# Performance work log

Measured on AMD Instinct MI355X. Metric: run time of the kernel, lower is better.

Reference implementation:

```python
"""Hymba-style hybrid decoder layer with parallel head groups.

Each layer: macaron half-step SwiGLU FFN -> parallel token mixing (stick-breaking
attention heads | forgetting-attention (FoX) heads with QK-norm, sharing one combined
input projection and one output projection) -> macaron half-step SwiGLU FFN.
Every sub-layer is pre-RMSNorm and adaLN-modulated (shift, scale, gate) by a
per-sequence conditioning vector c.

Inputs: x (BATCH, SEQ, D_MODEL), c (BATCH, D_MODEL), per-layer parameters stacked
on a leading DEPTH axis. Output: (BATCH, SEQ, D_MODEL).
"""
import jax
import jax.numpy as jnp
from jax import lax

D_MODEL = 1024
BATCH = 8
SEQ = 4096
DEPTH = 1

HEAD_DIM = 64
N_SB_HEADS = 8
N_FOX_HEADS = 8
SB_WIDTH = N_SB_HEADS * HEAD_DIM
FOX_WIDTH = N_FOX_HEADS * HEAD_DIM
MIX_WIDTH = SB_WIDTH + FOX_WIDTH
IN_WIDTH = 3 * SB_WIDTH + 3 * FOX_WIDTH + N_FOX_HEADS
D_FF = 2816
BLOCK_Q = 128
N_MOD = 9
EPS = 1e-6


def rms_norm(x, gain):
    xf = x.astype(jnp.float32)
    y = xf * lax.rsqrt(jnp.mean(xf * xf, axis=-1, keepdims=True) + EPS)
    return (y * gain.astype(jnp.float32)).astype(x.dtype)


def modulate(h, shift, scale):
    return h * (1 + scale[:, None, :]) + shift[:, None, :]


def swiglu(h, w_gate, w_up, w_down):
    return (jax.nn.silu(h @ w_gate) * (h @ w_up)) @ w_down


def split_heads(t, n_heads):
    b, s, _ = t.shape
    return t.reshape(b, s, n_heads, HEAD_DIM).transpose(0, 2, 1, 3)


def stick_breaking_attention(q, k, v):
    seq = q.shape[2]
    scale = HEAD_DIM ** -0.5
    outs = []
    for start in range(0, seq, BLOCK_Q):
        end = start + BLOCK_Q
        z = jnp.einsum('bhqd,bhkd->bhqk', q[:, :, start:end], k[:, :, :end]).astype(jnp.float32) * scale
        mask = jnp.arange(end)[None, :] < jnp.arange(start, end)[:, None]
        log_beta = jax.nn.log_sigmoid(z)
        log_keep = jnp.where(mask, jax.nn.log_sigmoid(-z), 0.0)
        later = lax.cumsum(log_keep, axis=3, reverse=True) - log_keep
        w = jnp.where(mask, jnp.exp(log_beta + later), 0.0)
        outs.append(jnp.einsum('bhqk,bhkd->bhqd', w.astype(v.dtype), v[:, :, :end]))
    return jnp.concatenate(outs, axis=2)


def forgetting_attention(q, k, v, log_f_cum):
    seq = q.shape[2]
    scale = HEAD_DIM ** -0.5
    outs = []
    for start in range(0, seq, BLOCK_Q):
        end = start + BLOCK_Q
        z = jnp.einsum('bhqd,bhkd->bhqk', q[:, :, start:end], k[:, :, :end]).astype(jnp.float32) * scale
        z = z + log_f_cum[:, :, start:end, None] - log_f_cum[:, :, None, :end]
        mask = jnp.arange(end)[None, :] <= jnp.arange(start, end)[:, None]
        p = jax.nn.softmax(jnp.where(mask, z, -jnp.inf), axis=-1)
        outs.append(jnp.einsum('bhqk,bhkd->bhqd', p.astype(v.dtype), v[:, :, :end]))
    return jnp.concatenate(outs, axis=2)


def hybrid_mixer(h, w_in, b_f, g_q, g_k, w_o):
    proj = h @ w_in
    splits = [SB_WIDTH, 2 * SB_WIDTH, 3 * SB_WIDTH,
              3 * SB_WIDTH + FOX_WIDTH, 3 * SB_WIDTH + 2 * FOX_WIDTH, 3 * SB_WIDTH + 3 * FOX_WIDTH]
    sb_q, sb_k, sb_v, fox_q, fox_k, fox_v, fox_f = jnp.split(proj, splits, axis=-1)
    sb_out = stick_breaking_attention(split_heads(sb_q, N_SB_HEADS), split_heads(sb_k, N_SB_HEADS),
                                      split_heads(sb_v, N_SB_HEADS))
    fq = rms_norm(split_heads(fox_q, N_FOX_HEADS), g_q[None, :, None, :])
    fk = rms_norm(split_heads(fox_k, N_FOX_HEADS), g_k[None, :, None, :])
    log_f = jax.nn.log_sigmoid((fox_f + b_f).astype(jnp.float32))
    log_f_cum = jnp.cumsum(log_f, axis=1).transpose(0, 2, 1)
    fox_out = forgetting_attention(fq, fk, split_heads(fox_v, N_FOX_HEADS), log_f_cum)
    heads = jnp.concatenate([sb_out, fox_out], axis=1)
    b, _, s, _ = heads.shape
    return heads.transpose(0, 2, 1, 3).reshape(b, s, MIX_WIDTH) @ w_o


def setup_inputs(seed: int = 0) -> dict:
    key = jax.random.key(seed)
    ks = jax.random.split(key, 20)
    nrm = jax.random.normal
    d_s = D_MODEL ** -0.5
    return {
        'x': nrm(ks[0], (BATCH, SEQ, D_MODEL), jnp.float32),
        'c': nrm(ks[1], (BATCH, D_MODEL), jnp.float32),
        'w_mod': nrm(ks[2], (DEPTH, D_MODEL, N_MOD * D_MODEL), jnp.float32) * (0.1 * d_s),
        'b_mod': nrm(ks[3], (DEPTH, N_MOD * D_MODEL), jnp.float32) * 0.01,
        'g_ffn1': 1.0 + 0.02 * nrm(ks[4], (DEPTH, D_MODEL), jnp.float32),
        'w1_gate': nrm(ks[5], (DEPTH, D_MODEL, D_FF), jnp.float32) * d_s,
        'w1_up': nrm(ks[6], (DEPTH, D_MODEL, D_FF), jnp.float32) * d_s,
        'w1_down': nrm(ks[7], (DEPTH, D_FF, D_MODEL), jnp.float32) * D_FF ** -0.5,
        'g_mix': 1.0 + 0.02 * nrm(ks[8], (DEPTH, D_MODEL), jnp.float32),
        'w_in': nrm(ks[9], (DEPTH, D_MODEL, IN_WIDTH), jnp.float32) * d_s,
        'b_f': jax.random.uniform(ks[10], (DEPTH, N_FOX_HEADS), jnp.float32, 1.0, 4.0),
        'g_q': 1.0 + 0.02 * nrm(ks[11], (DEPTH, N_FOX_HEADS, HEAD_DIM), jnp.float32),
        'g_k': 1.0 + 0.02 * nrm(ks[12], (DEPTH, N_FOX_HEADS, HEAD_DIM), jnp.float32),
        'w_o': nrm(ks[13], (DEPTH, MIX_WIDTH, D_MODEL), jnp.float32) * MIX_WIDTH ** -0.5,
        'g_ffn2': 1.0 + 0.02 * nrm(ks[14], (DEPTH, D_MODEL), jnp.float32),
        'w2_gate': nrm(ks[15], (DEPTH, D_MODEL, D_FF), jnp.float32) * d_s,
        'w2_up': nrm(ks[16], (DEPTH, D_MODEL, D_FF), jnp.float32) * d_s,
        'w2_down': nrm(ks[17], (DEPTH, D_FF, D_MODEL), jnp.float32) * D_FF ** -0.5,
    }


def reference(x, c, w_mod, b_mod, g_ffn1, w1_gate, w1_up, w1_down, g_mix, w_in, b_f, g_q, g_k,
              w_o, g_ffn2, w2_gate, w2_up, w2_down):
    c_act = jax.nn.silu(c)
    for l in range(DEPTH):
        mod = c_act @ w_mod[l] + b_mod[l]
        sh1, sc1, ga1, sh2, sc2, ga2, sh3, sc3, ga3 = jnp.split(mod, N_MOD, axis=-1)
        h = modulate(rms_norm(x, g_ffn1[l]), sh1, sc1)
        x = x + 0.5 * (1 + ga1[:, None, :]) * swiglu(h, w1_gate[l], w1_up[l], w1_down[l])
        h = modulate(rms_norm(x, g_mix[l]), sh2, sc2)
        x = x + (1 + ga2[:, None, :]) * hybrid_mixer(h, w_in[l], b_f[l], g_q[l], g_k[l], w_o[l])
        h = modulate(rms_norm(x, g_ffn2[l]), sh3, sc3)
        x = x + 0.5 * (1 + ga3[:, None, :]) * swiglu(h, w2_gate[l], w2_up[l], w2_down[l])
    return x
```

## Files before the change

### kernel.hip

```cpp
#include <hip/hip_runtime.h>
#include <hip/hip_cooperative_groups.h>
#include <hip/hip_bf16.h>
#include <cstdio>
#include <cstdint>
#include <cmath>
namespace cg = cooperative_groups;
namespace pg8 {
#define PG8_LAS __attribute__((address_space(3)))
typedef unsigned short bf16_t;
typedef short bf16x8 __attribute__((ext_vector_type(8)));
typedef float f32x4 __attribute__((ext_vector_type(4)));
typedef unsigned u32x4 __attribute__((ext_vector_type(4)));
constexpr int BM = 256, BK = 64, HALF = 128, HTB = HALF * BK * 2  , STAGE_BYTES = 8 * HTB, NXCD = 8, WGM = 8;

__host__ __device__ __forceinline__ int lds_byte(int r, int c) { const int st = (r >> 4) * 2 + (c >> 5), rr = r & 15, cc = c & 31, ob = rr * 64 + cc * 2; return st * 1024 + (ob ^ (((ob >> 9) & 1) << 5)); }
__host__ __device__ __forceinline__ void stage_rc(int b, int& R, int& C) { const int st = b / 1024, sb = b % 1024, swz = sb ^ (((sb >> 9) & 1) << 5); R = (st >> 1) * 16 + swz / 64; C = (st & 1) * 32 + (swz % 64) / 2; }
__host__ __device__ __forceinline__ int perm32(int rho) { const int n = rho >> 4, i = rho & 15; return 8 * (i >> 2) + 4 * n + (i & 3); }

struct Unit { int pm, pn; };
struct Gemm { const bf16_t* A; const bf16_t* Bt; int M, N, K; };

struct StaticOrder {
    int nM, nN, nwg, G, c;
    __host__ __device__ void init(int M, int N, int G_, int c_) { nM = M / BM; nN = N / BM; nwg = nM * nN; G = G_; c = c_; }
    __host__ __device__ bool next(int i, Unit& u) const {
        const long L = (long)i * G + c; if (L >= nwg) return false;
        int wgid = (int)L; { const int q = nwg / NXCD, r = nwg % NXCD, xcd = wgid % NXCD, off = wgid / NXCD; wgid = (xcd < r ? xcd * (q + 1) : r * (q + 1) + (xcd - r) * q) + off; }
        const int nig = WGM * nN, gid = wgid / nig, fm = gid * WGM, gsz = (nM - fm) < WGM ? (nM - fm) : WGM;
        u.pm = fm + ((wgid % nig) % gsz); u.pn = (wgid % nig) / gsz; return true;
    }
    __device__ __forceinline__ void a_ready(const Unit&) const {}
    __device__ __forceinline__ void done(const Unit&) const {}
};

__device__ __forceinline__ unsigned cvt_pk_bf16(float lo, float hi) { unsigned r; asm volatile("v_cvt_pk_bf16_f32 %0, %1, %2" : "=v"(r) : "v"(lo), "v"(hi)); return r; }
typedef float f32x2 __attribute__((ext_vector_type(2)));
typedef unsigned u32x2 __attribute__((ext_vector_type(2)));
__device__ __forceinline__ float fast_rcp(float x) { return __builtin_amdgcn_rcpf(x); }
__device__ __forceinline__ float fast_exp2(float x) { return __builtin_amdgcn_exp2f(x); }
struct EpiSwiGLU {
    static constexpr bool PERM = true, AFTER_DRAIN = false;
    bf16_t* O; int ldc;
    __device__ __forceinline__ void operator()(const f32x4 (&acc)[2][2][4][2], const Unit& u, int wr, int wc, int fr, int fq) const {
        const int row0 = u.pm * BM + wr * 64 + fr; const int col0 = u.pn * HALF + wc * 32 + 8 * fq;
#pragma unroll
        for (int ai = 0; ai < 2; ++ai)
#pragma unroll
            for (int m = 0; m < 4; ++m) {
                bf16_t* rowp = O + (size_t)(row0 + ai * HALF + m * 16) * ldc + col0;
                float r[8];
#pragma unroll
                for (int n = 0; n < 2; ++n)
#pragma unroll
                    for (int e = 0; e < 4; ++e) { const float g = acc[ai][0][m][n][e], up = acc[ai][1][m][n][e];
                        const float s = g * fast_rcp(1.0f + fast_exp2(g * -1.4426950408889634f)); r[n * 4 + e] = s * up; }
                u32x4 w; w.x = cvt_pk_bf16(r[0], r[1]); w.y = cvt_pk_bf16(r[2], r[3]); w.z = cvt_pk_bf16(r[4], r[5]); w.w = cvt_pk_bf16(r[6], r[7]);
                *(u32x4*)rowp = w;
            }
    }
};
__device__ __forceinline__ f32x4 bf2f_lo(u32x2 w) { return (f32x4){__uint_as_float(w.x << 16), __uint_as_float(w.x & 0xffff0000u), __uint_as_float(w.y << 16), __uint_as_float(w.y & 0xffff0000u)}; }
template <bool BIN, bool BOUT> struct EpiResid {
    static constexpr bool PERM = true, AFTER_DRAIN = false;
    const void* base; void* out; const float* gate; float mul;
    __device__ __forceinline__ void operator()(const f32x4 (&acc)[2][2][4][2], const Unit& u, int wr, int wc, int fr, int fq) const {
        const int row0 = u.pm * BM + wr * 64 + fr; const int col0 = u.pn * BM + wc * 32 + 8 * fq;
        const float* grow = gate + (size_t)(u.pm >> 4) * 9216 + col0;
        f32x4 gv[2][2];
#pragma unroll
        for (int bj = 0; bj < 2; ++bj)
#pragma unroll
            for (int n = 0; n < 2; ++n) { const f32x4 g = *(const f32x4*)(grow + bj * HALF + 4 * n); gv[bj][n] = (g + 1.0f) * mul; }
        f32x4 (&ac)[2][2][4][2] = const_cast<f32x4 (&)[2][2][4][2]>(acc);
#pragma unroll
        for (int ai = 0; ai < 2; ++ai)
#pragma unroll
            for (int bj = 0; bj < 2; ++bj)
#pragma unroll
                for (int m = 0; m < 4; ++m)
#pragma unroll
                    for (int n = 0; n < 2; ++n) ac[ai][bj][m][n] = ac[ai][bj][m][n] * gv[bj][n];
        asm volatile("" ::: "memory");
        const unsigned lane_el = (unsigned)((wr * 64 + fr) * 1024 + wc * 32 + 8 * fq);
        const size_t tile_el = (size_t)u.pm * BM * 1024 + (size_t)u.pn * BM;
        const char* bb = (const char*)base + tile_el * (BIN ? 2 : 4); char* ob = (char*)out + tile_el * (BOUT ? 2 : 4);
        const unsigned lb = lane_el * (BIN ? 2u : 4u), lo_ = lane_el * (BOUT ? 2u : 4u);
#define RG_EL(ai, m, bj) ((size_t)(((ai) * HALF + (m) * 16) * 1024 + (bj) * HALF))
        if (BIN) {
            u32x4 bw[2][4][2];
#pragma unroll
            for (int ai = 0; ai < 2; ++ai)
#pragma unroll
                for (int m = 0; m < 4; ++m)
#pragma unroll
                    for (int bj = 0; bj < 2; ++bj) bw[ai][m][bj] = *(const u32x4*)(bb + RG_EL(ai, m, bj) * 2 + lb);
            asm volatile("" ::: "memory");
#pragma unroll
            for (int ai = 0; ai < 2; ++ai)
#pragma unroll
                for (int m = 0; m < 4; ++m)
#pragma unroll
                    for (int bj = 0; bj < 2; ++bj) { const u32x4 w_ = bw[ai][m][bj]; const f32x4 b0 = bf2f_lo((u32x2){w_.x, w_.y}), b1 = bf2f_lo((u32x2){w_.z, w_.w});
                        const f32x4 o0 = b0 + ac[ai][bj][m][0], o1 = b1 + ac[ai][bj][m][1];
                        if (BOUT) { u32x4 w; w.x = cvt_pk_bf16(o0[0], o0[1]); w.y = cvt_pk_bf16(o0[2], o0[3]); w.z = cvt_pk_bf16(o1[0], o1[1]); w.w = cvt_pk_bf16(o1[2], o1[3]); *(u32x4*)(ob + RG_EL(ai, m, bj) * 2 + lo_) = w; }
                        else { *(f32x4*)(ob + RG_EL(ai, m, bj) * 4 + lo_) = o0; *(f32x4*)(ob + RG_EL(ai, m, bj) * 4 + lo_ + 16) = o1; } }
        } else {
#pragma unroll
            for (int ai = 0; ai < 2; ++ai) {
                f32x4 bf_[4][2][2];
#pragma unroll
                for (int m = 0; m < 4; ++m)
#pragma unroll
                    for (int bj = 0; bj < 2; ++bj) { const char* bp = bb + RG_EL(ai, m, bj) * 4 + lb; bf_[m][bj][0] = *(const f32x4*)bp; bf_[m][bj][1] = *(const f32x4*)(bp + 16); }
                asm volatile("" ::: "memory");
#pragma unroll
                for (int m = 0; m < 4; ++m)
#pragma unroll
                    for (int bj = 0; bj < 2; ++bj) { const f32x4 o0 = bf_[m][bj][0] + ac[ai][bj][m][0], o1 = bf_[m][bj][1] + ac[ai][bj][m][1];
                        if (BOUT) { u32x4 w; w.x = cvt_pk_bf16(o0[0], o0[1]); w.y = cvt_pk_bf16(o0[2], o0[3]); w.z = cvt_pk_bf16(o1[0], o1[1]); w.w = cvt_pk_bf16(o1[2], o1[3]); *(u32x4*)(ob + RG_EL(ai, m, bj) * 2 + lo_) = w; }
                        else { *(f32x4*)(ob + RG_EL(ai, m, bj) * 4 + lo_) = o0; *(f32x4*)(ob + RG_EL(ai, m, bj) * 4 + lo_ + 16) = o1; } }
                asm volatile("" ::: "memory");
            }
        }
#undef RG_EL
    }
};
struct EpiQKV {
    static constexpr bool PERM = true, AFTER_DRAIN = false;
    bf16_t* O; const float* gq; const float* gk; float qscale;
    __device__ __forceinline__ void operator()(const f32x4 (&acc)[2][2][4][2], const Unit& u, int wr, int wc, int fr, int fq) const {
        const int seg = u.pn >> 1, head = (u.pn & 1) * 4 + wc;
        const int row0 = u.pm * BM + wr * 64 + fr; const int col0 = u.pn * BM + wc * 64 + 8 * fq;
        const bool nrm = (seg == 3) || (seg == 4);
        const float sc = (seg == 0 || seg == 3) ? qscale : 1.0f;
        f32x4 gv[2][2];
#pragma unroll
        for (int bj = 0; bj < 2; ++bj)
#pragma unroll
            for (int n = 0; n < 2; ++n) { f32x4 g = (f32x4){1.f, 1.f, 1.f, 1.f};
                if (nrm) g = *(const f32x4*)((seg == 3 ? gq : gk) + head * 64 + bj * 32 + 8 * fq + 4 * n);
                gv[bj][n] = g * sc; }
#pragma unroll
        for (int ai = 0; ai < 2; ++ai)
#pragma unroll
            for (int m = 0; m < 4; ++m) {
                float rs = 1.0f;
                if (nrm) { float ss = 0.f;
#pragma unroll
                    for (int bj = 0; bj < 2; ++bj)
#pragma unroll
                        for (int n = 0; n < 2; ++n) { const f32x4 x = acc[ai][bj][m][n]; ss += (x[0] * x[0] + x[1] * x[1]) + (x[2] * x[2] + x[3] * x[3]); }
                    ss += __shfl_xor(ss, 16); ss += __shfl_xor(ss, 32);
                    rs = __builtin_amdgcn_rsqf(ss * (1.0f / 64.0f) + 1e-6f); }
                bf16_t* rowp = O + (size_t)(row0 + ai * HALF + m * 16) * 3072 + col0;
#pragma unroll
                for (int bj = 0; bj < 2; ++bj) { const f32x4 v0 = acc[ai][bj][m][0] * rs * gv[bj][0], v1 = acc[ai][bj][m][1] * rs * gv[bj][1];
                    u32x4 w; w.x = cvt_pk_bf16(v0[0], v0[1]); w.y = cvt_pk_bf16(v0[2], v0[3]); w.z = cvt_pk_bf16(v1[0], v1[1]); w.w = cvt_pk_bf16(v1[2], v1[3]);
                    *(u32x4*)(rowp + bj * 32) = w; }
            }
    }
};
template <class Epi, class Sched, bool ALIGN_EPI = false, bool SP2 = false>
__device__ __forceinline__ void gemm_phase(PG8_LAS unsigned char* lds, const Gemm g, const Sched& S, const Epi& E) {
    int tid_ = threadIdx.x; asm volatile("" : "+v"(tid_)); const int tid = tid_, wid = __builtin_amdgcn_readfirstlane(tid >> 6), lane = tid & 63, wr = wid >> 2, wc = wid & 3, fr = lane & 15, fq = lane >> 4;
    const int K = g.K, nt = K / BK;
    unsigned voffA[2], voffB[2];
#pragma unroll
    for (int i = 0; i < 2; ++i) { int R, C; stage_rc(tid * 16 + i * 8192, R, C); const int Rb = Epi::PERM ? ((R & ~31) + perm32(R & 31)) : R;
        voffA[i] = (unsigned)(R * K + C) * 2u; voffB[i] = (unsigned)(Rb * K + C) * 2u; }
    const size_t kstep = (size_t)(BK * 2);
    const size_t hstep = (size_t)HALF * K * 2;
    const size_t tstep = 2 * hstep;
    const unsigned ldsw = (unsigned)wid * 1024u;
    const int aoff = lds_byte(wr * 64 + fr, fq * 8), boff = lds_byte(wc * 32 + fr, fq * 8);
#define PG8_SA(b, h) (((b) * 2 + (h)) * HTB)
#define PG8_SB(b, h) ((4 + (b) * 2 + (h)) * HTB)
#define PG8_STAGE(bufoff, gbase, voff) do { _Pragma("unroll") for (int _i = 0; _i < 2; ++_i) \
        __builtin_amdgcn_global_load_lds((const unsigned*)((const char*)(gbase) + (voff)[_i]), (PG8_LAS unsigned*)(lds + (bufoff) + ldsw + _i * 8192), 16, 0, 0); } while (0)
#define PG8_LDA(dst, b, h) do { _Pragma("unroll") for (int m = 0; m < 4; ++m) _Pragma("unroll") for (int k = 0; k < 2; ++k) dst[m][k] = *(const PG8_LAS bf16x8*)(lds + PG8_SA(b, h) + aoff + m * 2048 + k * 1024); } while (0)
#define PG8_LDB(dst, b, h) do { _Pragma("unroll") for (int n = 0; n < 2; ++n) _Pragma("unroll") for (int k = 0; k < 2; ++k) dst[n][k] = *(const PG8_LAS bf16x8*)(lds + PG8_SB(b, h) + boff + n * 2048 + k * 1024); } while (0)
#define PG8_MMA(ai, bj, At, Bt) do { __builtin_amdgcn_s_setprio(1); _Pragma("unroll") for (int m = 0; m < 4; ++m) _Pragma("unroll") for (int n = 0; n < 2; ++n) _Pragma("unroll") for (int k = 0; k < 2; ++k) \
        acc[ai][bj][m][n] = __builtin_amdgcn_mfma_f32_16x16x32_bf16(Bt[n][k], At[m][k], acc[ai][bj][m][n], 0, 0, 0); __builtin_amdgcn_s_setprio(0); } while (0)
#define PG8_WAIT_V(n) asm volatile("s_waitcnt vmcnt(" #n ")" ::: "memory")
#define PG8_WAIT_L(n) asm volatile("s_waitcnt lgkmcnt(" #n ")" ::: "memory")
#define PG8_BAR __builtin_amdgcn_s_barrier()
#define PG8_SCHED __builtin_amdgcn_sched_barrier(0)
    Unit cur, nxt; int ui = 0;
    if (!S.next(0, cur)) return;
    f32x4 acc[2][2][4][2];
#pragma unroll
    for (int a = 0; a < 2; ++a)
#pragma unroll
        for (int b = 0; b < 2; ++b)
#pragma unroll
            for (int m = 0; m < 4; ++m)
#pragma unroll
                for (int n = 0; n < 2; ++n) acc[a][b][m][n] = (f32x4){0.f, 0.f, 0.f, 0.f};
    bf16x8 At[4][2], B0[2][2], B1[2][2];
    const char* cA = (const char*)g.A + (size_t)cur.pm * tstep; const char* cB = (const char*)g.Bt + (size_t)cur.pn * tstep;
    S.a_ready(cur);
    if constexpr (SP2) {
        PG8_STAGE(PG8_SB(0, 0), cB, voffB); PG8_STAGE(PG8_SB(0, 1), cB + hstep, voffB); PG8_STAGE(PG8_SA(0, 0), cA, voffA); PG8_STAGE(PG8_SA(0, 1), cA + hstep, voffA);
        if (wr == 1) PG8_BAR;
        PG8_WAIT_V(2); PG8_BAR;
        PG8_STAGE(PG8_SB(1, 0), cB + kstep, voffB); PG8_STAGE(PG8_SA(1, 0), cA + kstep, voffA); PG8_STAGE(PG8_SB(1, 1), cB + hstep + kstep, voffB);
        PG8_WAIT_V(6); PG8_BAR;
// ... 169 lines not shown
        int t, slot;
        if (FOX) { t = NT - 1 - it; slot = it & 1; } else { t = (wid < 4) ? NT - 3 - it : NT - 1 - it; slot = t & 3; }
        AWAIT_BAR();
        if (FOX ? FOX_SKIP : SB_EARLY_EXIT) {
            const u32x4 f0 = *(ALAS const u32x4*)(flags), f1 = *(ALAS const u32x4*)(flags + 4);
            if ((f0.x & f0.y & f0.z & f0.w & f1.x & f1.y & f1.z & f1.w) != 0u) break;
        }
        if (FOX) { if (it + 1 < NT) ADMA(t - 1, slot ^ 1); }
        else { const int tn = NT - 4 - it; if (tn >= 0) ADMA(tn, tn & 3); if (t < 0) { if (lane == 0) flags[wid] = 1u; continue; } }
        if (KVBLK * t > qlast) continue;
        const bool band = (KVBLK * t + KVBLK - 1 > q0 + wid * 32 - (FOX ? 0 : 1));
        f32x16 p0, p1;
        if (FOX) { const ALAS f32x4* bp = (const ALAS f32x4*)(lds + L_B + slot * 256 + hi * 128);
            const f32x4 c0 = bp[0], c1 = bp[1], c2 = bp[2], c3 = bp[3], c4 = bp[4], c5 = bp[5], c6 = bp[6], c7 = bp[7];
            p0 = (f32x16){c0[0], c0[1], c0[2], c0[3], c1[0], c1[1], c1[2], c1[3], c2[0], c2[1], c2[2], c2[3], c3[0], c3[1], c3[2], c3[3]};
            p1 = (f32x16){c4[0], c4[1], c4[2], c4[3], c5[0], c5[1], c5[2], c5[3], c6[0], c6[1], c6[2], c6[3], c7[0], c7[1], c7[2], c7[3]};
        } else { p0 = f32x16{}; p1 = f32x16{}; }
        VFrag vf; v_issue(vf, vb0 + slot * SLOTB);
        { const ALAS unsigned char* kp = lds + L_K + slot * SLOTB + hi * 1024 + r32 * 16;
#pragma unroll
          for (int d0 = 0; d0 < 4; ++d0) { const bf16x8 b0 = *(const ALAS bf16x8*)(kp + d0 * 2048), b1 = *(const ALAS bf16x8*)(kp + d0 * 2048 + 512);
              p0 = __builtin_amdgcn_mfma_f32_32x32x16_bf16(b0, qr[d0], p0, 0, 0, 0); p1 = __builtin_amdgcn_mfma_f32_32x32x16_bf16(b1, qr[d0], p1, 0, 0, 0); } }
        const int kbase = KVBLK * t + hi * 32;
        if (FOX) {
            if (band) {
#pragma unroll
                for (int r = 0; r < 16; ++r) { if (kbase + r > qpos) p0[r] = -INFINITY; if (kbase + 16 + r > qpos) p1[r] = -INFINITY; } }
            float mx = fmaxf(p0[0], p1[0]);
#pragma unroll
            for (int r = 1; r < 16; ++r) mx = fmaxf(mx, fmaxf(p0[r], p1[r]));
            { auto rr = __builtin_amdgcn_permlane32_swap(__float_as_uint(mx), __float_as_uint(mx), false, false); mx = fmaxf(__uint_as_float(rr[0]), __uint_as_float(rr[1])); }
            const float m_new = fmaxf(m_run, mx);
            if (__any(m_new > m_run)) {
                const float alpha = __builtin_amdgcn_exp2f(m_run - m_new); l_run *= alpha; m_run = m_new;
                if (hi == 0) wsf[r32] = alpha;
                asm volatile("s_waitcnt lgkmcnt(0)" ::: "memory");
#pragma unroll
                for (int g = 0; g < 4; ++g) { const f32x4 a = *(const ALAS f32x4*)(wsf + 8 * g + 4 * hi);
#pragma unroll
                    for (int e = 0; e < 4; ++e) { o[0][4 * g + e] *= a[e]; o[1][4 * g + e] *= a[e]; } }
            }
            float sacc = 0.f;
#pragma unroll
            for (int r = 0; r < 16; ++r) { p0[r] = __builtin_amdgcn_exp2f(p0[r] - m_run); p1[r] = __builtin_amdgcn_exp2f(p1[r] - m_run); sacc += p0[r] + p1[r]; }
            l_run += sacc;
            if (FOX_SKIP) {
                const float b0 = *(const ALAS float*)(lds + L_B + slot * 256);
                const bool dead = __all(sbound + b0 - m_run < -150.0f);
                if (lane == 0) flags[wid] = dead ? 1u : 0u; }
        } else {
            float acc = 1.0f;
#pragma unroll
            for (int e = 31; e >= 0; --e) {
                const float s = fminf(e < 16 ? p0[e] : p1[e - 16], 100.0f);
                const float tt = __builtin_amdgcn_exp2f(s);
                float kp_ = __builtin_amdgcn_rcpf(1.0f + tt); bool dead = false;
                if (band) { dead = (kbase + e >= qpos); kp_ = dead ? 1.0f : kp_; }
                acc *= kp_; const float w = dead ? 0.0f : tt * acc;
                if (e < 16) p0[e] = w; else p1[e - 16] = w;
            }
            auto rr = __builtin_amdgcn_permlane32_swap(__float_as_uint(acc), __float_as_uint(acc), false, false);
            const float t_lo = __uint_as_float(rr[0]), t_hi = __uint_as_float(rr[1]);
            const float off = hi ? Rp : Rp * t_hi;
#pragma unroll
            for (int r = 0; r < 16; ++r) { p0[r] *= off; p1[r] *= off; }
            Rp = Rp * t_lo * t_hi;
            if (SB_EARLY_EXIT) { const bool alldead = __all(Rp == 0.0f); if (lane == 0) flags[wid] = alldead ? 1u : 0u; }
        }
        u32x4 pw0, pw1, pw2, pw3;
        pw0 = (u32x4){cvtpk_s(p0[0], p0[1]), cvtpk_s(p0[2], p0[3]), cvtpk_s(p0[4], p0[5]), cvtpk_s(p0[6], p0[7])};
        pw1 = (u32x4){cvtpk_s(p0[8], p0[9]), cvtpk_s(p0[10], p0[11]), cvtpk_s(p0[12], p0[13]), cvtpk_s(p0[14], p0[15])};
        pw2 = (u32x4){cvtpk_s(p1[0], p1[1]), cvtpk_s(p1[2], p1[3]), cvtpk_s(p1[4], p1[5]), cvtpk_s(p1[6], p1[7])};
        pw3 = (u32x4){cvtpk_s(p1[8], p1[9]), cvtpk_s(p1[10], p1[11]), cvtpk_s(p1[12], p1[13]), cvtpk_s(p1[14], p1[15])};
        pv_mma(o, vf, __builtin_bit_cast(bf16x8, pw0), __builtin_bit_cast(bf16x8, pw1), __builtin_bit_cast(bf16x8, pw2), __builtin_bit_cast(bf16x8, pw3));
    }
    unsigned nxq = 0u; if (tid == 0) nxq = atomicAdd(qc, 1u);
    float rli[16];
    if (FOX) {
        { auto rr = __builtin_amdgcn_permlane32_swap(__float_as_uint(l_run), __float_as_uint(l_run), false, false); l_run = __uint_as_float(rr[0]) + __uint_as_float(rr[1]); }
        if (hi == 0) wsf[32 + r32] = l_run;
        asm volatile("s_waitcnt lgkmcnt(0)" ::: "memory");
#pragma unroll
        for (int r = 0; r < 16; ++r) rli[r] = __builtin_amdgcn_rcpf(wsf[32 + crow(r, hi)]);
    } else {
#pragma unroll
        for (int r = 0; r < 16; ++r) rli[r] = 1.0f;
    }
    bf16* Ow = O + (rowbase + q0 + wid * 32) * OPITCH + ((FOX ? 8 : 0) + h) * 64;
    { ALAS bf16* stg = (ALAS bf16*)(lds + L_OST) + wid * 2048;
#pragma unroll
      for (int r = 0; r < 16; ++r) { const int orow = crow(r, hi);
#pragma unroll
          for (int d0 = 0; d0 < 2; ++d0) stg[orow * 64 + d0 * 32 + r32] = (bf16)(cvtpk_s(o[d0][r] * rli[r], 0.f) & 0xffffu); }
      asm volatile("s_waitcnt lgkmcnt(0)" ::: "memory");
#pragma unroll
      for (int i = 0; i < 4; ++i) { const int row = i * 8 + (lane >> 3), ch = lane & 7; const u32x4 v = *(const ALAS u32x4*)(stg + row * 64 + ch * 8); *(u32x4*)(Ow + (long)row * OPITCH + ch * 8) = v; } }
    if (tid == 0) *qslot = nxq;
    asm volatile("s_waitcnt vmcnt(0) lgkmcnt(0)\n\ts_barrier" ::: "memory");
#undef ADMA
}
#undef AWAIT_BAR
#undef ASBAR
}
namespace fox {
using bf16 = unsigned short;
using bf16x8 = __attribute__((ext_vector_type(8))) short;
using s16x4 = __attribute__((ext_vector_type(4))) short;
using f32x16 = __attribute__((ext_vector_type(16))) float;
using f32x4 = __attribute__((ext_vector_type(4))) float;
using u32x4 = __attribute__((ext_vector_type(4))) unsigned;
constexpr int SEQ = 4096, DM = 3072, OPITCH = 1024, D = 64, NW = 8, QBLK = 32, QB = 256, KVBLK = 64;
// ... 189 lines not shown
#pragma unroll
    for (int i = 0; i < 4; ++i) { const int row = i * 8 + (lane >> 3), ch = lane & 7; const u32x4 v = *(const __attribute__((address_space(3))) u32x4*)(stg + row * 64 + ch * 8); *(u32x4*)(Ow + (long)row * OPITCH + ch * 8) = v; } }
  if (tid == 0) *qslot = nxq;
  asm volatile("s_waitcnt vmcnt(0) lgkmcnt(0)\n\ts_barrier" ::: "memory");
#undef DMA_K
#undef DMA_V
#undef ALOAD
#undef CMASK
#undef START
#undef RESC
#undef ROT
#undef PKW
#undef PAF
#undef VFR
#undef PIN
#undef MX3
#undef GAPA
#undef GAPB
#undef EX
#undef VRD
#undef KRD
#undef KRDA
#undef STEP
#undef ENDW
}
#undef KOFF
#undef SBAR
#undef WAIT_BAR
}
constexpr int NWAVES = 8;
constexpr int BATCH = 8, SEQ = 4096, D = 1024, FF = 2816, M = BATCH * SEQ, NMOD = 9 * D, INW = 3080, NQKV = 3072;
constexpr float EPS = 1e-6f, LOG2E = 1.4426950408889634f;
constexpr size_t MiB = 1u << 20;
constexpr size_t WS_MOD = 0, WS_LF = 1 * MiB, WS_KB = 2 * MiB, WS_CTL = 3 * MiB, WS_W1GU = 4 * MiB, WS_W1D = 16 * MiB, WS_W2GU = 22 * MiB, WS_W2D = 34 * MiB, WS_WIN = 40 * MiB, WS_WO = 46 * MiB, WS_KB16 = 48 * MiB,
                 WS_H = 64 * MiB, WS_ACT = 128 * MiB, WS_X1 = 320 * MiB, WS_END = 384 * MiB;
constexpr int RING_BYTES = 131072, MISC_OFF = RING_BYTES + 320, LDS_BYTES = 147456;
static_assert(att::L_BYTES <= RING_BYTES && fox::LDS_BYTES <= RING_BYTES, "attention LDS");
#define LAS __attribute__((address_space(3)))
typedef unsigned short bf16;
typedef unsigned v4u __attribute__((ext_vector_type(4)));
typedef unsigned v2u __attribute__((ext_vector_type(2)));
typedef float f32x4 __attribute__((ext_vector_type(4)));
__device__ __forceinline__ unsigned f2bf(float f) { unsigned u = __builtin_bit_cast(unsigned, f); return (u + 0x7fffu + ((u >> 16) & 1u)) >> 16; }
__device__ __forceinline__ unsigned pk2(float lo, float hi) { return f2bf(lo) | (f2bf(hi) << 16); }
__device__ __forceinline__ float wave_sum(float v) {
#pragma unroll
    for (int o = 1; o < 64; o <<= 1) v += __shfl_xor(v, o);
    return v;
}
struct Params {
    const float *x, *c, *w_mod, *b_mod, *g_ffn1, *w1_gate, *w1_up, *w1_down, *g_mix, *w_in, *b_f, *g_q, *g_k, *w_o, *g_ffn2, *w2_gate, *w2_up, *w2_down;
    float* out; unsigned char* ws;
};
__device__ __forceinline__ void transpose_item(const float* W, int K, int ldw, bf16* WT, int k0, int n0, int dst_n0, LAS float* scr, int lane) {
#pragma unroll
    for (int i = 0; i < 32; ++i) { const int kk = 2 * i + (lane >> 5); scr[kk * 33 + (lane & 31)] = W[(size_t)(k0 + kk) * ldw + n0 + (lane & 31)]; }
    asm volatile("s_waitcnt lgkmcnt(0)" ::: "memory");
    const int c = lane & 7;
#pragma unroll
    for (int j = 0; j < 4; ++j) { const int n = (lane >> 3) + 8 * j; const LAS float* s = scr + (8 * c) * 33 + n;
        v4u o; o.x = pk2(s[0 * 33], s[1 * 33]); o.y = pk2(s[2 * 33], s[3 * 33]); o.z = pk2(s[4 * 33], s[5 * 33]); o.w = pk2(s[6 * 33], s[7 * 33]);
        *(v4u*)(WT + (size_t)(dst_n0 + n) * K + k0 + 8 * c) = o; }
    asm volatile("s_waitcnt lgkmcnt(0)" ::: "memory");
}
__device__ __forceinline__ int dst_row_block(int mode, int n0) {
    if (mode == 1) return 256 * (n0 >> 7) + (n0 & 127);
    if (mode == 2) return 256 * (n0 >> 7) + 128 + (n0 & 127);
    if (mode == 3) { const int pn = n0 >> 8, wc = (n0 >> 6) & 3, bj = (n0 >> 5) & 1; return 256 * pn + 128 * bj + 32 * wc; }
    return n0;
}
__device__ __forceinline__ void convert_matrix(const float* W, int K, int ldw, int N, bf16* WT, int mode, int& base, int gw, int NGW, LAS float* scr, int lane) {
    const int nblk = N / 32, items = (K / 64) * nblk;
    int first = (gw - base % NGW + NGW) % NGW;
    for (int it = first; it < items; it += NGW) { const int kb = it / nblk, nb = it % nblk; transpose_item(W, K, ldw, WT, 64 * kb, 32 * nb, dst_row_block(mode, 32 * nb), scr, lane); }
    base += items;
}
__device__ __forceinline__ void mod_item(const Params& p, int nb, LAS unsigned char* lds, int tid) {
    LAS float* sc = (LAS float*)lds;
    LAS float* red = (LAS float*)(lds + 32768);
    for (int i = tid; i < 8192; i += 512) { const int k = i >> 3, b = i & 7; const float v = p.c[b * D + k]; sc[i] = v / (1.0f + __expf(-v)); }
    __syncthreads();
    const int kg = tid >> 5, cgp = tid & 31; const int col = nb * 128 + 4 * cgp;
    f32x4 acc[8];
#pragma unroll
    for (int b = 0; b < 8; ++b) acc[b] = (f32x4){0.f, 0.f, 0.f, 0.f};
#pragma unroll 8
    for (int kk = 0; kk < 64; ++kk) { const int k = kg * 64 + kk; const f32x4 w = *(const f32x4*)(p.w_mod + (size_t)k * NMOD + col);
        const f32x4 s0 = *(const LAS f32x4*)(sc + k * 8), s1 = *(const LAS f32x4*)(sc + k * 8 + 4);
        acc[0] += w * s0[0]; acc[1] += w * s0[1]; acc[2] += w * s0[2]; acc[3] += w * s0[3]; acc[4] += w * s1[0]; acc[5] += w * s1[1]; acc[6] += w * s1[2]; acc[7] += w * s1[3]; }
#pragma unroll
    for (int b = 0; b < 8; ++b) *(LAS f32x4*)(red + (kg * 8 + b) * 128 + 4 * cgp) = acc[b];
    __syncthreads();
    for (int o = tid; o < 1024; o += 512) { const int b = o >> 7, cc = o & 127; float s = p.b_mod[nb * 128 + cc];
#pragma unroll
        for (int g = 0; g < 16; ++g) s += red[(g * 8 + b) * 128 + cc];
        ((float*)(p.ws + WS_MOD))[b * NMOD + nb * 128 + cc] = s; }
    __syncthreads();
}
template <bool FOXF, bool XB16>
__device__ __forceinline__ void norm_phase(const Params& p, const void* X, const float* g, int sh_off, int sc_off, bf16* H, LAS unsigned char* lds, int gw, int NGW, int lane, int tid) {
    LAS float* wf = (LAS float*)lds;
    if (FOXF) { for (int i = tid; i < 8192; i += 512) wf[i] = p.w_in[(size_t)(i >> 3) * INW + NQKV + (i & 7)]; __syncthreads(); }
    const float* mod = (const float*)(p.ws + WS_MOD);
    for (int m0 = gw * 16; m0 < M; m0 += NGW * 16) {
    const int b = m0 / SEQ;
    f32x4 a[4], sh[4];
#pragma unroll
    for (int j = 0; j < 4; ++j) { const int col = 4 * lane + 256 * j; const f32x4 gv = *(const f32x4*)(g + col), sv = *(const f32x4*)(mod + (size_t)b * NMOD + sc_off + col);
        a[j] = gv * (sv + 1.0f); sh[j] = *(const f32x4*)(mod + (size_t)b * NMOD + sh_off + col); }
    for (int r4 = 0; r4 < 16; r4 += 4) {
        v2u rb[4][4]; f32x4 rf[4][4];
#pragma unroll
        for (int q = 0; q < 4; ++q)
#pragma unroll
            for (int j = 0; j < 4; ++j) {
                if (XB16) rb[q][j] = *(const v2u*)((const bf16*)X + (size_t)(m0 + r4 + q) * D + 4 * lane + 256 * j);
                else rf[q][j] = *(const f32x4*)((const float*)X + (size_t)(m0 + r4 + q) * D + 4 * lane + 256 * j); }
#pragma unroll
        for (int q = 0; q < 4; ++q) { const int m = m0 + r4 + q;
        f32x4 v[4]; float ss = 0.f;
#pragma unroll
        for (int j = 0; j < 4; ++j) {
            if (XB16) { const v2u w = rb[q][j]; v[j] = (f32x4){__uint_as_float(w.x << 16), __uint_as_float(w.x & 0xffff0000u), __uint_as_float(w.y << 16), __uint_as_float(w.y & 0xffff0000u)}; }
            else v[j] = rf[q][j];
            ss += (v[j].x * v[j].x + v[j].y * v[j].y) + (v[j].z * v[j].z + v[j].w * v[j].w); }
        const float rstd = __builtin_amdgcn_rsqf(wave_sum(ss) * (1.0f / D) + EPS);
#pragma unroll
// ... 59 lines not shown
struct XcdBarrier {
    unsigned* bar; unsigned x;
    volatile LAS unsigned* st;
};

__device__ __forceinline__ XcdBarrier xcd_barrier_post(unsigned* bar, volatile LAS unsigned* st) {
    XcdBarrier b; b.bar = bar; b.x = xb_xcc_id(); b.st = st;
    if (threadIdx.x == 0) (void)xb_add(&bar[XB_XCNT(b.x)], 1u);
    return b;
}
__device__ __forceinline__ void xcd_barrier_complete(unsigned* bar, unsigned x, unsigned& nloc, unsigned& nx) {
    const unsigned G = gridDim.x * gridDim.y * gridDim.z;
    unsigned sum, cnt, mine, sp = 0u;
    for (;;) {
        sum = 0u; cnt = 0u; mine = 0u;
#pragma unroll
        for (unsigned j = 0; j < 16; ++j) { const unsigned c = xb_ld(&bar[XB_XCNT(j)]); sum += c; cnt += (c > 0u) ? 1u : 0u; mine = (j == x) ? c : mine; }
        if (sum == G) break;
        __builtin_amdgcn_s_sleep(1);
        if ((++sp & 255u) == 0u) { if (xb_ld(&bar[XB_TMO])) break; if (sp > XB_SPIN_CAP) { atomicAdd(&bar[XB_TMO], 1u); break; } }
    }
    nloc = mine > 0u ? mine : 1u; nx = cnt > 0u ? cnt : 1u;
}

__device__ __forceinline__ void xcd_barrier(const XcdBarrier& b) {
    asm volatile("s_waitcnt vmcnt(0)" ::: "memory");
    __syncthreads();
    if (threadIdx.x == 0) {
        unsigned* bar = b.bar;
        __builtin_amdgcn_s_waitcnt(0);
        unsigned nloc = b.st[0], nx = b.st[1];
        if (nloc == 0u) { xcd_barrier_complete(bar, b.x, nloc, nx); b.st[0] = nloc; b.st[1] = nx; }
        const unsigned old = xb_add(&bar[XB_XSUB(b.x)], 1u);
        const unsigned gen = old / nloc;
        if (old + 1u == (gen + 1u) * nloc) {
            __builtin_amdgcn_fence(__ATOMIC_RELEASE, "agent");
            asm volatile("s_waitcnt vmcnt(0)" ::: "memory");
            const unsigned og = xb_add(&bar[XB_TOP], 1u);
            const unsigned tg = og / nx;
            if (og + 1u == (tg + 1u) * nx) xb_add(&bar[XB_TOPGEN], 1u);
            else XB_SPIN(xb_ld(&bar[XB_TOPGEN]) == tg, bar);
            __builtin_amdgcn_fence(__ATOMIC_ACQUIRE, "agent");
            xb_add(&bar[XB_XGEN(b.x)], 1u);
            asm volatile("s_waitcnt vmcnt(0)" ::: "memory");
        } else {
            XB_SPIN(xb_ld(&bar[XB_XGEN(b.x)]) == gen, bar);
            __builtin_amdgcn_fence(__ATOMIC_ACQUIRE, "agent");
            asm volatile("s_waitcnt vmcnt(0)" ::: "memory");
        }
    }
    __syncthreads();
}

#ifndef RESID_ALIGN
#define RESID_ALIGN true
#endif
#ifndef FOX_PIPE
#define FOX_PIPE 1
#endif
#ifndef DUP_MISC
#define DUP_MISC 0
#endif
#ifndef DUP_ATT_FOX
#define DUP_ATT_FOX 0
#endif
#ifndef DUP_ATT_SB
#define DUP_ATT_SB 1
#endif
#ifndef DUP_GU
#define DUP_GU 0
#endif
#ifndef DUP_D1
#define DUP_D1 0
#endif
#ifndef DUP_SYNC
#define DUP_SYNC 0
#endif
__global__ void __launch_bounds__(NWAVES * 64, 2) hymba_fwd(Params p) {
    extern __shared__ __attribute__((aligned(16))) unsigned char lds_raw[];
    LAS unsigned char* lds = (LAS unsigned char*)lds_raw;
    cg::grid_group grid = cg::this_grid();
    const int wave = __builtin_amdgcn_readfirstlane((int)threadIdx.x >> 6);
    const int G = gridDim.x, bx = blockIdx.x;
#define FRESH_TID() int tid = threadIdx.x; asm volatile("" : "+v"(tid)); const int lane = tid & 63
    const int vcu = (G % 8 == 0) ? (bx % 8) * (G / 8) + bx / 8 : bx;
    const int gw = vcu * NWAVES + wave, NGW = G * NWAVES;
    unsigned char* ws = p.ws;
    volatile LAS unsigned* MISC = (volatile LAS unsigned*)(lds + MISC_OFF);
    if (threadIdx.x < 32) MISC[threadIdx.x] = 0u;
    unsigned* barw = (unsigned*)(ws + WS_CTL);
    __syncthreads();
    XcdBarrier xbar = xcd_barrier_post(barw, MISC + 8);
    if (ws == nullptr) grid.sync();
    float* mod = (float*)(ws + WS_MOD);
    bf16 *W1GU = (bf16*)(ws + WS_W1GU), *W1D = (bf16*)(ws + WS_W1D), *W2GU = (bf16*)(ws + WS_W2GU), *W2D = (bf16*)(ws + WS_W2D), *WIN = (bf16*)(ws + WS_WIN), *WO = (bf16*)(ws + WS_WO);
    bf16 *H = (bf16*)(ws + WS_H), *ACT = (bf16*)(ws + WS_ACT), *X1 = (bf16*)(ws + WS_X1);

    for (int rep_ = 0; rep_ < 1 + DUP_MISC; ++rep_)
    { FRESH_TID(); for (int nb = bx; nb < NMOD / 128; nb += G) mod_item(p, nb, lds, tid);
      LAS float* scr = (LAS float*)(lds + wave * 16384); int base = 0;
      convert_matrix(p.w1_gate, D, FF, FF, W1GU, 1, base, gw, NGW, scr, lane);
      convert_matrix(p.w1_up, D, FF, FF, W1GU, 2, base, gw, NGW, scr, lane);
      convert_matrix(p.w1_down, FF, D, D, W1D, 0, base, gw, NGW, scr, lane);
      convert_matrix(p.w_in, D, INW, NQKV, WIN, 3, base, gw, NGW, scr, lane);
      convert_matrix(p.w_o, D, D, D, WO, 0, base, gw, NGW, scr, lane);
      convert_matrix(p.w2_gate, D, FF, FF, W2GU, 1, base, gw, NGW, scr, lane);
      convert_matrix(p.w2_up, D, FF, FF, W2GU, 2, base, gw, NGW, scr, lane);
      convert_matrix(p.w2_down, FF, D, D, W2D, 0, base, gw, NGW, scr, lane); }
    xcd_barrier(xbar);
    for (int rep_ = 0; rep_ < 10 * DUP_SYNC; ++rep_) xcd_barrier(xbar);
    for (int rep_ = 0; rep_ < 1 + DUP_MISC; ++rep_)
    { FRESH_TID(); norm_phase<false, false>(p, p.x, p.g_ffn1, 0 * D, 1 * D, H, lds, gw, NGW, lane, tid); }
    xcd_barrier(xbar);
    for (int rep_ = 0; rep_ < 1 + DUP_GU; ++rep_)
    { pg8::Gemm g{H, W1GU, M, 2 * FF, D}; pg8::StaticOrder S; S.init(M, 2 * FF, G, bx); pg8::EpiSwiGLU E{ACT, FF};
      pg8::gemm_phase<pg8::EpiSwiGLU, pg8::StaticOrder, true, true>(lds, g, S, E); }
    xcd_barrier(xbar);
    for (int rep_ = 0; rep_ < 1 + DUP_D1; ++rep_)
    { pg8::Gemm g{ACT, W1D, M, D, FF}; pg8::StaticOrder S; S.init(M, D, G, bx); pg8::EpiResid<false, true> E{p.x, X1, mod + 2 * D, 0.5f};
      pg8::gemm_phase<pg8::EpiResid<false, true>, pg8::StaticOrder, RESID_ALIGN, true>(lds, g, S, E); }
    xcd_barrier(xbar);
    for (int rep_ = 0; rep_ < 1 + DUP_MISC; ++rep_)
    { FRESH_TID(); norm_phase<true, true>(p, X1, p.g_mix, 3 * D, 4 * D, H, lds, gw, NGW, lane, tid); }
    xcd_barrier(xbar);
    if (bx < 64) { FRESH_TID(); cumsum_item(p, bx, lds, tid, lane, wave); }
    { pg8::Gemm g{H, WIN, M, NQKV, D}; pg8::StaticOrder S; S.init(M, NQKV, G, bx); pg8::EpiQKV E{ACT, p.g_q, p.g_k, 0.125f * LOG2E};
      pg8::gemm_phase<pg8::EpiQKV, pg8::StaticOrder, true, true>(lds, g, S, E); }
    xcd_barrier(xbar);
    { const float* KB = (const float*)(ws + WS_KB); unsigned* qctr = (unsigned*)(ws + WS_CTL + 65536);
      { FRESH_TID(); float a = fabsf(p.g_q[wave * 64 + lane]), c = fabsf(p.g_k[wave * 64 + lane]);
#pragma unroll
        for (int o_ = 1; o_ < 64; o_ <<= 1) { a = fmaxf(a, __shfl_xor(a, o_)); c = fmaxf(c, __shfl_xor(c, o_)); }
        if (lane == 0) MISC[24 + wave] = __float_as_uint(64.0f * 0.125f * LOG2E * a * c * 1.02f + 0.5f); }
      const unsigned home = xbar.x & 7u;
      for (unsigned kq = 0; kq < 8u; ++kq) {
          const unsigned qi = (home + kq) & 7u; unsigned* qc = qctr + 64 * qi;
          if (threadIdx.x == 0) MISC[16] = atomicAdd(qc, 1u);
          __syncthreads();
          for (;;) {
              const unsigned u = MISC[16];
              if (u >= 256u) break;
              const int kind = (u < 128u) ? 1 : 0, v = u & 127, qb = 15 - (v >> 3), b = (int)qi, h = v & 7;
              const float sbound = __uint_as_float(MISC[24 + h]);
              if (kind) fox::fox_unit<8>(b, h, qb, ACT, KB, (const fox::u32x4*)(ws + WS_KB16), sbound, H, lds, qc, MISC + 16);
              else att::attn_unit<false>(b, h, qb, ACT, KB, p.g_q, p.g_k, H, lds, qc, MISC + 16);
          }
          __syncthreads();
      } }
    xcd_barrier(xbar);
    { pg8::Gemm g{H, WO, M, D, D}; pg8::StaticOrder S; S.init(M, D, G, bx); pg8::EpiResid<true, true> E{X1, X1, mod + 5 * D, 1.0f};
      pg8::gemm_phase<pg8::EpiResid<true, true>, pg8::StaticOrder, RESID_ALIGN, true>(lds, g, S, E); }
    xcd_barrier(xbar);
    for (int rep_ = 0; rep_ < 1 + DUP_MISC; ++rep_)
    { FRESH_TID(); norm_phase<false, true>(p, X1, p.g_ffn2, 6 * D, 7 * D, H, lds, gw, NGW, lane, tid); }
    xcd_barrier(xbar);
    { pg8::Gemm g{H, W2GU, M, 2 * FF, D}; pg8::StaticOrder S; S.init(M, 2 * FF, G, bx); pg8::EpiSwiGLU E{ACT, FF};
      pg8::gemm_phase<pg8::EpiSwiGLU, pg8::StaticOrder, true, true>(lds, g, S, E); }
    xcd_barrier(xbar);
    { pg8::Gemm g{ACT, W2D, M, D, FF}; pg8::StaticOrder S; S.init(M, D, G, bx); pg8::EpiResid<true, false> E{X1, p.out, mod + 8 * D, 0.5f};
      pg8::gemm_phase<pg8::EpiResid<true, false>, pg8::StaticOrder, RESID_ALIGN, true>(lds, g, S, E); }
}

extern "C" void kernel_launch(void* const* d_in, const int* in_sizes, int n_in, void* d_out, int out_size, void* d_ws, size_t ws_size, hipStream_t stream) {
    static int grid = 0;
    if (grid == 0) {
        if (n_in != 18 || in_sizes[0] != M * D || out_size != M * D || ws_size < WS_END) { fprintf(stderr, "kernel_launch: unexpected shapes (n_in %d, in0 %d, out %d, ws %zu)\n", n_in, n_in > 0 ? in_sizes[0] : -1, out_size, ws_size); grid = -1; return; }
        int dev = 0, cus = 0, per_cu = 0;
        (void)hipGetDevice(&dev); (void)hipDeviceGetAttribute(&cus, hipDeviceAttributeMultiprocessorCount, dev);
        if (hipFuncSetAttribute((const void*)hymba_fwd, hipFuncAttributeMaxDynamicSharedMemorySize, LDS_BYTES) != hipSuccess) { fprintf(stderr, "kernel_launch: hipFuncSetAttribute failed\n"); grid = -1; return; }
        if (hipOccupancyMaxActiveBlocksPerMultiprocessor(&per_cu, (const void*)hymba_fwd, NWAVES * 64, LDS_BYTES) != hipSuccess || per_cu < 1) { fprintf(stderr, "kernel_launch: occupancy query says %d\n", per_cu); per_cu = 1; }
        (void)hipGetLastError();
        grid = cus * per_cu;
    }
    if (grid < 0) return;
    if (hipMemsetAsync((char*)d_ws + WS_CTL, 0, 131072, stream) != hipSuccess) { fprintf(stderr, "kernel_launch: memset of control words failed\n"); return; }
    Params p{};
    const float** pp = (const float**)&p;
    for (int i = 0; i < 18; ++i) pp[i] = (const float*)d_in[i];
    p.out = (float*)d_out; p.ws = (unsigned char*)d_ws;
    void* args[] = {&p};
    hipError_t e = hipLaunchCooperativeKernel((const void*)hymba_fwd, dim3(grid), dim3(NWAVES * 64), args, LDS_BYTES, stream);
    if (e != hipSuccess) fprintf(stderr, "cooperative launch failed: %s (grid %d)\n", hipGetErrorString(e), grid);
}
```

Before: 1.540 ms.

## Fold exp2 scales into converted weights and simplify several epilogues

Weight conversion now multiplies some matrices by -log2(e) or -ln2 so the SwiGLU epilogue can call exp2 directly and pack its math into 2-wide vectors. The residual epilogue applies the gate inside the add and computes addresses directly rather than scaling the accumulators in place. The stick-breaking weight loop drops the clamp and computes each weight as the difference of running products. The QK-norm switches from the hardware rsq builtin to 1/sqrtf. The aim is fewer ALU instructions in epilogues and inner loops. The risks are that scaling the gate weights would also change the up or down products if the scaled mode covers them, and that removing the clamp can overflow.

```diff
diff --git a/kernel.hip b/kernel.hip
--- a/kernel.hip
+++ b/kernel.hip
@@ -42,19 +42,22 @@
     static constexpr bool PERM = true, AFTER_DRAIN = false;
     bf16_t* O; int ldc;
     __device__ __forceinline__ void operator()(const f32x4 (&acc)[2][2][4][2], const Unit& u, int wr, int wc, int fr, int fq) const {
+        typedef float f32x2v __attribute__((ext_vector_type(2)));
         const int row0 = u.pm * BM + wr * 64 + fr; const int col0 = u.pn * HALF + wc * 32 + 8 * fq;
 #pragma unroll
         for (int ai = 0; ai < 2; ++ai)
 #pragma unroll
             for (int m = 0; m < 4; ++m) {
                 bf16_t* rowp = O + (size_t)(row0 + ai * HALF + m * 16) * ldc + col0;
-                float r[8];
+                f32x2v r[4];
 #pragma unroll
                 for (int n = 0; n < 2; ++n)
 #pragma unroll
-                    for (int e = 0; e < 4; ++e) { const float g = acc[ai][0][m][n][e], up = acc[ai][1][m][n][e];
-                        const float s = g * fast_rcp(1.0f + fast_exp2(g * -1.4426950408889634f)); r[n * 4 + e] = s * up; }
-                u32x4 w; w.x = cvt_pk_bf16(r[0], r[1]); w.y = cvt_pk_bf16(r[2], r[3]); w.z = cvt_pk_bf16(r[4], r[5]); w.w = cvt_pk_bf16(r[6], r[7]);
+                    for (int e = 0; e < 4; e += 2) { const f32x2v a = (f32x2v){acc[ai][0][m][n][e], acc[ai][0][m][n][e + 1]}, up = (f32x2v){acc[ai][1][m][n][e], acc[ai][1][m][n][e + 1]};
+                        f32x2v t; t.x = fast_exp2(a.x); t.y = fast_exp2(a.y);
+                        const f32x2v den = t + 1.0f; f32x2v rc; rc.x = fast_rcp(den.x); rc.y = fast_rcp(den.y);
+                        r[n * 2 + (e >> 1)] = (a * up) * rc; }
+                u32x4 w; w.x = cvt_pk_bf16(r[0].x, r[0].y); w.y = cvt_pk_bf16(r[1].x, r[1].y); w.z = cvt_pk_bf16(r[2].x, r[2].y); w.w = cvt_pk_bf16(r[3].x, r[3].y);
                 *(u32x4*)rowp = w;
             }
     }
@@ -71,58 +74,36 @@
         for (int bj = 0; bj < 2; ++bj)
 #pragma unroll
             for (int n = 0; n < 2; ++n) { const f32x4 g = *(const f32x4*)(grow + bj * HALF + 4 * n); gv[bj][n] = (g + 1.0f) * mul; }
-        f32x4 (&ac)[2][2][4][2] = const_cast<f32x4 (&)[2][2][4][2]>(acc);
-#pragma unroll
-        for (int ai = 0; ai < 2; ++ai)
-#pragma unroll
-            for (int bj = 0; bj < 2; ++bj)
+        if (BIN) {
+#pragma unroll
+            for (int ai = 0; ai < 2; ++ai) {
+                u32x4 bw[4][2];
 #pragma unroll
                 for (int m = 0; m < 4; ++m)
 #pragma unroll
-                    for (int n = 0; n < 2; ++n) ac[ai][bj][m][n] = ac[ai][bj][m][n] * gv[bj][n];
-        asm volatile("" ::: "memory");
-        const unsigned lane_el = (unsigned)((wr * 64 + fr) * 1024 + wc * 32 + 8 * fq);
-        const size_t tile_el = (size_t)u.pm * BM * 1024 + (size_t)u.pn * BM;
-        const char* bb = (const char*)base + tile_el * (BIN ? 2 : 4); char* ob = (char*)out + tile_el * (BOUT ? 2 : 4);
-        const unsigned lb = lane_el * (BIN ? 2u : 4u), lo_ = lane_el * (BOUT ? 2u : 4u);
-#define RG_EL(ai, m, bj) ((size_t)(((ai) * HALF + (m) * 16) * 1024 + (bj) * HALF))
-        if (BIN) {
-            u32x4 bw[2][4][2];
-#pragma unroll
-            for (int ai = 0; ai < 2; ++ai)
-#pragma unroll
-                for (int m = 0; m < 4; ++m)
-#pragma unroll
-                    for (int bj = 0; bj < 2; ++bj) bw[ai][m][bj] = *(const u32x4*)(bb + RG_EL(ai, m, bj) * 2 + lb);
-            asm volatile("" ::: "memory");
-#pragma unroll
-            for (int ai = 0; ai < 2; ++ai)
-#pragma unroll
-                for (int m = 0; m < 4; ++m)
-#pragma unroll
-                    for (int bj = 0; bj < 2; ++bj) { const u32x4 w_ = bw[ai][m][bj]; const f32x4 b0 = bf2f_lo((u32x2){w_.x, w_.y}), b1 = bf2f_lo((u32x2){w_.z, w_.w});
-                        const f32x4 o0 = b0 + ac[ai][bj][m][0], o1 = b1 + ac[ai][bj][m][1];
-                        if (BOUT) { u32x4 w; w.x = cvt_pk_bf16(o0[0], o0[1]); w.y = cvt_pk_bf16(o0[2], o0[3]); w.z = cvt_pk_bf16(o1[0], o1[1]); w.w = cvt_pk_bf16(o1[2], o1[3]); *(u32x4*)(ob + RG_EL(ai, m, bj) * 2 + lo_) = w; }
-                        else { *(f32x4*)(ob + RG_EL(ai, m, bj) * 4 + lo_) = o0; *(f32x4*)(ob + RG_EL(ai, m, bj) * 4 + lo_ + 16) = o1; } }
-        } else {
-#pragma unroll
-            for (int ai = 0; ai < 2; ++ai) {
-                f32x4 bf_[4][2][2];
-#pragma unroll
-                for (int m = 0; m < 4; ++m)
-#pragma unroll
-                    for (int bj = 0; bj < 2; ++bj) { const char* bp = bb + RG_EL(ai, m, bj) * 4 + lb; bf_[m][bj][0] = *(const f32x4*)bp; bf_[m][bj][1] = *(const f32x4*)(bp + 16); }
+                    for (int bj = 0; bj < 2; ++bj) bw[m][bj] = *(const u32x4*)((const bf16_t*)base + (size_t)(row0 + ai * HALF + m * 16) * 1024 + col0 + bj * HALF);
                 asm volatile("" ::: "memory");
 #pragma unroll
-                for (int m = 0; m < 4; ++m)
-#pragma unroll
-                    for (int bj = 0; bj < 2; ++bj) { const f32x4 o0 = bf_[m][bj][0] + ac[ai][bj][m][0], o1 = bf_[m][bj][1] + ac[ai][bj][m][1];
-                        if (BOUT) { u32x4 w; w.x = cvt_pk_bf16(o0[0], o0[1]); w.y = cvt_pk_bf16(o0[2], o0[3]); w.z = cvt_pk_bf16(o1[0], o1[1]); w.w = cvt_pk_bf16(o1[2], o1[3]); *(u32x4*)(ob + RG_EL(ai, m, bj) * 2 + lo_) = w; }
-                        else { *(f32x4*)(ob + RG_EL(ai, m, bj) * 4 + lo_) = o0; *(f32x4*)(ob + RG_EL(ai, m, bj) * 4 + lo_ + 16) = o1; } }
+                for (int m = 0; m < 4; ++m) { const size_t off = (size_t)(row0 + ai * HALF + m * 16) * 1024 + col0;
+#pragma unroll
+                    for (int bj = 0; bj < 2; ++bj) { const u32x4 w_ = bw[m][bj]; const f32x4 b0 = bf2f_lo((u32x2){w_.x, w_.y}), b1 = bf2f_lo((u32x2){w_.z, w_.w});
+                        const f32x4 o0 = b0 + gv[bj][0] * acc[ai][bj][m][0], o1 = b1 + gv[bj][1] * acc[ai][bj][m][1];
+                        if (BOUT) { u32x4 w; w.x = cvt_pk_bf16(o0[0], o0[1]); w.y = cvt_pk_bf16(o0[2], o0[3]); w.z = cvt_pk_bf16(o1[0], o1[1]); w.w = cvt_pk_bf16(o1[2], o1[3]); *(u32x4*)((bf16_t*)out + off + bj * HALF) = w; }
+                        else { *(f32x4*)((float*)out + off + bj * HALF) = o0; *(f32x4*)((float*)out + off + bj * HALF + 4) = o1; } } }
                 asm volatile("" ::: "memory");
             }
+        } else {
+#pragma unroll
+            for (int ai = 0; ai < 2; ++ai)
+#pragma unroll
+                for (int m = 0; m < 4; ++m) { const size_t off = (size_t)(row0 + ai * HALF + m * 16) * 1024 + col0;
+#pragma unroll
+                    for (int bj = 0; bj < 2; ++bj) { const f32x4 b0 = *(const f32x4*)((const float*)base + off + bj * HALF), b1 = *(const f32x4*)((const float*)base + off + bj * HALF + 4);
+                        const f32x4 o0 = b0 + gv[bj][0] * acc[ai][bj][m][0], o1 = b1 + gv[bj][1] * acc[ai][bj][m][1];
+                        if (BOUT) { u32x4 w; w.x = cvt_pk_bf16(o0[0], o0[1]); w.y = cvt_pk_bf16(o0[2], o0[3]); w.z = cvt_pk_bf16(o1[0], o1[1]); w.w = cvt_pk_bf16(o1[2], o1[3]); *(u32x4*)((bf16_t*)out + off + bj * HALF) = w; }
+                        else { *(f32x4*)((float*)out + off + bj * HALF) = o0; *(f32x4*)((float*)out + off + bj * HALF + 4) = o1; } }
+                    if (m & 1) asm volatile("" ::: "memory"); }
         }
-#undef RG_EL
     }
 };
 struct EpiQKV {
@@ -151,7 +132,7 @@
 #pragma unroll
                         for (int n = 0; n < 2; ++n) { const f32x4 x = acc[ai][bj][m][n]; ss += (x[0] * x[0] + x[1] * x[1]) + (x[2] * x[2] + x[3] * x[3]); }
                     ss += __shfl_xor(ss, 16); ss += __shfl_xor(ss, 32);
-                    rs = __builtin_amdgcn_rsqf(ss * (1.0f / 64.0f) + 1e-6f); }
+                    rs = 1.0f / sqrtf(ss * (1.0f / 64.0f) + 1e-6f); }
                 bf16_t* rowp = O + (size_t)(row0 + ai * HALF + m * 16) * 3072 + col0;
 #pragma unroll
                 for (int bj = 0; bj < 2; ++bj) { const f32x4 v0 = acc[ai][bj][m][0] * rs * gv[bj][0], v1 = acc[ai][bj][m][1] * rs * gv[bj][1];
@@ -427,11 +408,10 @@
             float acc = 1.0f;
 #pragma unroll
             for (int e = 31; e >= 0; --e) {
-                const float s = fminf(e < 16 ? p0[e] : p1[e - 16], 100.0f);
-                const float tt = __builtin_amdgcn_exp2f(s);
-                float kp_ = __builtin_amdgcn_rcpf(1.0f + tt); bool dead = false;
-                if (band) { dead = (kbase + e >= qpos); kp_ = dead ? 1.0f : kp_; }
-                acc *= kp_; const float w = dead ? 0.0f : tt * acc;
+                const float tt = __builtin_amdgcn_exp2f(e < 16 ? p0[e] : p1[e - 16]);
+                float kp_ = __builtin_amdgcn_rcpf(1.0f + tt);
+                if (band) { const bool dead = (kbase + e >= qpos); kp_ = dead ? 1.0f : kp_; }
+                const float accn = acc * kp_; const float w = acc - accn; acc = accn;
                 if (e < 16) p0[e] = w; else p1[e - 16] = w;
             }
             auto rr = __builtin_amdgcn_permlane32_swap(__float_as_uint(acc), __float_as_uint(acc), false, false);
@@ -727,9 +707,9 @@
     const float *x, *c, *w_mod, *b_mod, *g_ffn1, *w1_gate, *w1_up, *w1_down, *g_mix, *w_in, *b_f, *g_q, *g_k, *w_o, *g_ffn2, *w2_gate, *w2_up, *w2_down;
     float* out; unsigned char* ws;
 };
-__device__ __forceinline__ void transpose_item(const float* W, int K, int ldw, bf16* WT, int k0, int n0, int dst_n0, LAS float* scr, int lane) {
-#pragma unroll
-    for (int i = 0; i < 32; ++i) { const int kk = 2 * i + (lane >> 5); scr[kk * 33 + (lane & 31)] = W[(size_t)(k0 + kk) * ldw + n0 + (lane & 31)]; }
+__device__ __forceinline__ void transpose_item(const float* W, int K, int ldw, bf16* WT, int k0, int n0, int dst_n0, float scale, LAS float* scr, int lane) {
+#pragma unroll
+    for (int i = 0; i < 32; ++i) { const int kk = 2 * i + (lane >> 5); scr[kk * 33 + (lane & 31)] = W[(size_t)(k0 + kk) * ldw + n0 + (lane & 31)] * scale; }
     asm volatile("s_waitcnt lgkmcnt(0)" ::: "memory");
     const int c = lane & 7;
 #pragma unroll
@@ -746,8 +726,9 @@
 }
 __device__ __forceinline__ void convert_matrix(const float* W, int K, int ldw, int N, bf16* WT, int mode, int& base, int gw, int NGW, LAS float* scr, int lane) {
     const int nblk = N / 32, items = (K / 64) * nblk;
+    const float scale = (mode == 1) ? -1.4426950408889634f : (mode == 2) ? -0.6931471805599453f : 1.0f;
     int first = (gw - base % NGW + NGW) % NGW;
-    for (int it = first; it < items; it += NGW) { const int kb = it / nblk, nb = it % nblk; transpose_item(W, K, ldw, WT, 64 * kb, 32 * nb, dst_row_block(mode, 32 * nb), scr, lane); }
+    for (int it = first; it < items; it += NGW) { const int kb = it / nblk, nb = it % nblk; transpose_item(W, K, ldw, WT, 64 * kb, 32 * nb, dst_row_block(mode, 32 * nb), scale, scr, lane); }
     base += items;
 }
 __device__ __forceinline__ void mod_item(const Params& p, int nb, LAS unsigned char* lds, int tid) {
@@ -913,6 +894,9 @@
     __syncthreads();
 }
 
+#ifndef GU_ALIGN
+#define GU_ALIGN true
+#endif
 #ifndef RESID_ALIGN
 #define RESID_ALIGN true
 #endif
@@ -975,7 +959,7 @@
     xcd_barrier(xbar);
     for (int rep_ = 0; rep_ < 1 + DUP_GU; ++rep_)
     { pg8::Gemm g{H, W1GU, M, 2 * FF, D}; pg8::StaticOrder S; S.init(M, 2 * FF, G, bx); pg8::EpiSwiGLU E{ACT, FF};
-      pg8::gemm_phase<pg8::EpiSwiGLU, pg8::StaticOrder, true, true>(lds, g, S, E); }
+      pg8::gemm_phase<pg8::EpiSwiGLU, pg8::StaticOrder, GU_ALIGN, true>(lds, g, S, E); }
     xcd_barrier(xbar);
     for (int rep_ = 0; rep_ < 1 + DUP_D1; ++rep_)
     { pg8::Gemm g{ACT, W1D, M, D, FF}; pg8::StaticOrder S; S.init(M, D, G, bx); pg8::EpiResid<false, true> E{p.x, X1, mod + 2 * D, 0.5f};
@@ -1016,7 +1000,7 @@
     { FRESH_TID(); norm_phase<false, true>(p, X1, p.g_ffn2, 6 * D, 7 * D, H, lds, gw, NGW, lane, tid); }
     xcd_barrier(xbar);
     { pg8::Gemm g{H, W2GU, M, 2 * FF, D}; pg8::StaticOrder S; S.init(M, 2 * FF, G, bx); pg8::EpiSwiGLU E{ACT, FF};
-      pg8::gemm_phase<pg8::EpiSwiGLU, pg8::StaticOrder, true, true>(lds, g, S, E); }
+      pg8::gemm_phase<pg8::EpiSwiGLU, pg8::StaticOrder, GU_ALIGN, true>(lds, g, S, E); }
     xcd_barrier(xbar);
     { pg8::Gemm g{ACT, W2D, M, D, FF}; pg8::StaticOrder S; S.init(M, D, G, bx); pg8::EpiResid<true, false> E{X1, p.out, mod + 8 * D, 0.5f};
       pg8::gemm_phase<pg8::EpiResid<true, false>, pg8::StaticOrder, RESID_ALIGN, true>(lds, g, S, E); }
```

Result: no change. 1.522 ms (-1.1%).
